# Optimization experiments

Hardware: AMD Instinct MI355X
Metric: run time of the kernel (lower is better)

Reference implementation:

```python
"""Hybrid bidirectional encoder block (1 layer): macaron SwiGLU pair around a
Griffin-style gated parallel merge of two token mixers, then final RMSNorm.

Layer l:
  x = x + 1/2 * SwiGLU_1(RMSNorm(x))
  h = RMSNorm(x)
  [q_r,k_r,v_r,g_r, q_a,k_a,v_a, gate_r,gate_a] = h @ W_in   (one combined input projection)
  A: bidirectional multi-scale retention (chunkwise recurrent, one scan per direction,
     separate per-head decays, directions summed) -> per-head GroupNorm -> swish gate -> W_ret_out (D wide)
  B: windowed GQA (|n-m| <= 128) with per-head sink logit, rotary, banded 128-blocks -> W_att_out (D wide)
  x = x + W_out( sigmoid(gate_r) * A + sigmoid(gate_a) * B )
  x = x + 1/2 * SwiGLU_2(RMSNorm(x))
y = RMSNorm(x)

Input  x: (BATCH, SEQ, D_MODEL) float32.  Output: (BATCH, SEQ, D_MODEL).
All per-layer parameters carry a leading DEPTH axis.
"""
import jax, jax.numpy as jnp
from jax import lax
import numpy as np

D_MODEL = 1024
BATCH = 8
SEQ = 4096
DEPTH = 1

RET_HEADS = 4
RET_DK = 128
RET_DV = 128
RET_CHUNK = 128
RET_W = RET_HEADS * RET_DK
RET_VW = RET_HEADS * RET_DV
ATT_Q_HEADS = 8
ATT_KV_HEADS = 2
ATT_HD = 64
ATT_QW = ATT_Q_HEADS * ATT_HD
ATT_KVW = ATT_KV_HEADS * ATT_HD
WINDOW = 128
ATT_BLOCK = 128
ROPE_THETA = 10000.0
D_FF = 2752
EPS = 1e-6
IN_SIZES = (RET_W, RET_W, RET_VW, RET_VW, ATT_QW, ATT_KVW, ATT_KVW, D_MODEL, D_MODEL)
IN_COLS = sum(IN_SIZES)
IN_SPLITS = tuple(int(v) for v in np.cumsum(IN_SIZES)[:-1])


def rmsnorm(x, g):
    xf = x.astype(jnp.float32)
    y = xf * lax.rsqrt(jnp.mean(xf * xf, axis=-1, keepdims=True) + EPS)
    return (y * g.astype(jnp.float32)).astype(x.dtype)


def rope(x):
    s, d = x.shape[1], x.shape[-1]
    half = d // 2
    inv_freq = ROPE_THETA ** (-jnp.arange(half, dtype=jnp.float32) / half)
    ang = jnp.arange(s, dtype=jnp.float32)[:, None] * inv_freq[None, :]
    cos = jnp.cos(ang)[None, :, None, :].astype(x.dtype)
    sin = jnp.sin(ang)[None, :, None, :].astype(x.dtype)
    x1, x2 = x[..., :half], x[..., half:]
    return jnp.concatenate([x1 * cos - x2 * sin, x1 * sin + x2 * cos], axis=-1)


def swiglu(x, w_in, w_out):
    gu = x @ w_in
    g, u = jnp.split(gu, 2, axis=-1)
    return (jax.nn.silu(g) * u) @ w_out


def retention_dir(q, k, v, log_gamma, include_diag):
    """One-direction chunkwise retention. q,k: (B,H,S,dk), v: (B,H,S,dv).
    out_n = sum_{m<=n (or m<n)} gamma_h^(n-m) (q_n . k_m) v_m."""
    b, h, s, dk = q.shape
    dv = v.shape[-1]
    c = RET_CHUNK
    nc = s // c
    lg = log_gamma.astype(jnp.float32)
    idx = jnp.arange(c, dtype=jnp.float32)
    rel = idx[:, None] - idx[None, :]
    mask = (rel >= 0) if include_diag else (rel > 0)
    d_in = jnp.where(mask[None], jnp.exp(jnp.maximum(rel, 0.0)[None] * lg[:, None, None]), 0.0).astype(q.dtype)
    qc = q.reshape(b, h, nc, c, dk)
    kc = k.reshape(b, h, nc, c, dk)
    vc = v.reshape(b, h, nc, c, dv)
    scores = jnp.einsum('bhncd,bhnkd->bhnck', qc, kc) * d_in[None, :, None]
    inner = jnp.einsum('bhnck,bhnke->bhnce', scores, vc)
    k_dec = jnp.exp((c - 1 - idx)[None, :] * lg[:, None]).astype(q.dtype)
    kv = jnp.einsum('bhnkd,bhnke->nbhde', kc * k_dec[None, :, None, :, None], vc)
    g_c = jnp.exp(c * lg).astype(kv.dtype)[:, None, None]

    def step(state, kv_n):
        return g_c * state + kv_n, state

    _, states = lax.scan(step, jnp.zeros_like(kv[0]), kv)
    q_dec = jnp.exp((idx + 1.0)[None, :] * lg[:, None]).astype(q.dtype)
    cross = jnp.einsum('bhncd,nbhde->bhnce', qc * q_dec[None, :, None, :, None], states)
    return (inner + cross).reshape(b, h, s, dv)


def retention_branch(q, k, v, g, decay_fwd, decay_bwd, gn_gain, w_o):
    b, s = q.shape[0], q.shape[1]
    q = jnp.transpose(rope(q), (0, 2, 1, 3))
    k = jnp.transpose(rope(k) * (RET_DK ** -0.5), (0, 2, 1, 3))
    v = jnp.transpose(v, (0, 2, 1, 3))
    lg_f = -jnp.exp(decay_fwd.astype(jnp.float32))
    lg_b = -jnp.exp(decay_bwd.astype(jnp.float32))
    y_f = retention_dir(q, k, v, lg_f, True)
    y_b = retention_dir(q[:, :, ::-1], k[:, :, ::-1], v[:, :, ::-1], lg_b, False)[:, :, ::-1]
    y = (y_f + y_b).astype(jnp.float32)
    mu = jnp.mean(y, axis=-1, keepdims=True)
    var = jnp.mean(jnp.square(y - mu), axis=-1, keepdims=True)
    y = (y - mu) * lax.rsqrt(var + EPS)
    y = jnp.transpose(y, (0, 2, 1, 3)).reshape(b, s, RET_VW) * gn_gain.astype(jnp.float32)
    y = y.astype(g.dtype) * jax.nn.silu(g)
    return y @ w_o


def window_attention_branch(q, k, v, sink, w_o):
    b, s = q.shape[0], q.shape[1]
    nb = s // ATT_BLOCK
    grp = ATT_Q_HEADS // ATT_KV_HEADS
    q = rope(q)
    k = rope(k)
    qb = q.reshape(b, nb, ATT_BLOCK, ATT_KV_HEADS, grp, ATT_HD)
    pad = ((0, 0), (ATT_BLOCK, ATT_BLOCK), (0, 0), (0, 0))
    kp = jnp.pad(k, pad).reshape(b, nb + 2, ATT_BLOCK, ATT_KV_HEADS, ATT_HD)
    vp = jnp.pad(v, pad).reshape(b, nb + 2, ATT_BLOCK, ATT_KV_HEADS, ATT_HD)
    kb = jnp.concatenate([kp[:, :-2], kp[:, 1:-1], kp[:, 2:]], axis=2)
    vb = jnp.concatenate([vp[:, :-2], vp[:, 1:-1], vp[:, 2:]], axis=2)
    sc = jnp.einsum('bnqhgd,bnkhd->bnhgqk', qb, kb).astype(jnp.float32) * (ATT_HD ** -0.5)
    blk = jnp.arange(nb)
    qpos = blk[:, None] * ATT_BLOCK + jnp.arange(ATT_BLOCK)[None, :]
    kpos = (blk[:, None] - 1) * ATT_BLOCK + jnp.arange(3 * ATT_BLOCK)[None, :]
    valid = (jnp.abs(qpos[:, :, None] - kpos[:, None, :]) <= WINDOW) \
        & (kpos >= 0)[:, None, :] & (kpos < s)[:, None, :]
    sc = jnp.where(valid[None, :, None, None], sc, -jnp.inf)
    snk = sink.astype(jnp.float32).reshape(1, 1, ATT_KV_HEADS, grp, 1, 1)
    m = jnp.maximum(jnp.max(sc, axis=-1, keepdims=True), snk)
    p = jnp.exp(sc - m)
    p = p / (jnp.sum(p, axis=-1, keepdims=True) + jnp.exp(snk - m))
    o = jnp.einsum('bnhgqk,bnkhd->bnqhgd', p.astype(vb.dtype), vb).reshape(b, s, ATT_QW)
    return o @ w_o


def setup_inputs(seed: int = 0) -> dict:
    key = jax.random.key(seed)
    ks = jax.random.split(key, 20)

    def w(k, shape, fan_in):
        return jax.random.normal(k, shape, jnp.float32) * (fan_in ** -0.5)

    def gain(k, n):
        return 1.0 + 0.02 * jax.random.normal(k, (DEPTH, n), jnp.float32)

    base_decay = np.log(-np.log(1.0 - 2.0 ** (-5.0 - np.arange(RET_HEADS)))).astype(np.float32)
    x = jax.random.normal(ks[0], (BATCH, SEQ, D_MODEL), jnp.float32)
    return {
        "x": x,
        "norm_ffn1": gain(ks[1], D_MODEL),
        "ffn1_w_in": w(ks[2], (DEPTH, D_MODEL, 2 * D_FF), D_MODEL),
        "ffn1_w_out": w(ks[3], (DEPTH, D_FF, D_MODEL), D_FF),
        "norm_mix": gain(ks[4], D_MODEL),
        "w_in": w(ks[5], (DEPTH, D_MODEL, IN_COLS), D_MODEL),
        "ret_decay_fwd": jnp.asarray(base_decay)[None] + 0.05 * jax.random.normal(ks[6], (DEPTH, RET_HEADS), jnp.float32),
        "ret_decay_bwd": jnp.asarray(base_decay)[None] + 0.05 * jax.random.normal(ks[7], (DEPTH, RET_HEADS), jnp.float32),
        "ret_gn_gain": gain(ks[8], RET_VW),
        "w_ret_out": w(ks[9], (DEPTH, RET_VW, D_MODEL), RET_VW),
        "att_sink": 0.5 * jax.random.normal(ks[10], (DEPTH, ATT_Q_HEADS), jnp.float32),
        "w_att_out": w(ks[11], (DEPTH, ATT_QW, D_MODEL), ATT_QW),
        "w_out": w(ks[12], (DEPTH, D_MODEL, D_MODEL), D_MODEL),
        "norm_ffn2": gain(ks[13], D_MODEL),
        "ffn2_w_in": w(ks[14], (DEPTH, D_MODEL, 2 * D_FF), D_MODEL),
        "ffn2_w_out": w(ks[15], (DEPTH, D_FF, D_MODEL), D_FF),
        "norm_final": 1.0 + 0.02 * jax.random.normal(ks[16], (D_MODEL,), jnp.float32),
    }


def reference(x, norm_ffn1, ffn1_w_in, ffn1_w_out, norm_mix, w_in, ret_decay_fwd, ret_decay_bwd,
              ret_gn_gain, w_ret_out, att_sink, w_att_out, w_out, norm_ffn2, ffn2_w_in, ffn2_w_out,
              norm_final):
    b, s, _ = x.shape
    for l in range(DEPTH):
        x = x + 0.5 * swiglu(rmsnorm(x, norm_ffn1[l]), ffn1_w_in[l], ffn1_w_out[l])
        h = rmsnorm(x, norm_mix[l])
        proj = h @ w_in[l]
        q_r, k_r, v_r, g_r, q_a, k_a, v_a, gate_r, gate_a = jnp.split(proj, IN_SPLITS, axis=-1)
        y_ret = retention_branch(
            q_r.reshape(b, s, RET_HEADS, RET_DK), k_r.reshape(b, s, RET_HEADS, RET_DK),
            v_r.reshape(b, s, RET_HEADS, RET_DV), g_r,
            ret_decay_fwd[l], ret_decay_bwd[l], ret_gn_gain[l], w_ret_out[l])
        y_att = window_attention_branch(
            q_a.reshape(b, s, ATT_Q_HEADS, ATT_HD), k_a.reshape(b, s, ATT_KV_HEADS, ATT_HD),
            v_a.reshape(b, s, ATT_KV_HEADS, ATT_HD), att_sink[l], w_att_out[l])
        merged = jax.nn.sigmoid(gate_r) * y_ret + jax.nn.sigmoid(gate_a) * y_att
        x = x + merged @ w_out[l]
        x = x + 0.5 * swiglu(rmsnorm(x, norm_ffn2[l]), ffn2_w_in[l], ffn2_w_out[l])
    return rmsnorm(x, norm_final)
```

## Files before the change

### kernel.hip

```cpp
#include <hip/hip_runtime.h>
#include <hip/hip_cooperative_groups.h>
#include <cstdio>
#include <cstdint>
namespace cg = cooperative_groups;

#define LAS __attribute__((address_space(3)))
typedef unsigned short bf16_t;
typedef short bf16x8 __attribute__((ext_vector_type(8)));
typedef short bf16x4 __attribute__((ext_vector_type(4)));
typedef float f32x4 __attribute__((ext_vector_type(4)));
typedef float f32x2 __attribute__((ext_vector_type(2)));
typedef unsigned u32x4 __attribute__((ext_vector_type(4)));
typedef unsigned u32x2 __attribute__((ext_vector_type(2)));

constexpr int T = 32768, D = 1024, FF = 2752, FFP = 2816, NFF2 = 5632, NIN = 4864, SEQ = 4096;
constexpr float EPS = 1e-6f;

constexpr size_t MiB = 1u << 20;
constexpr size_t OFF_W1T = 0;
constexpr size_t OFF_W2T = 11 * MiB;
constexpr size_t OFF_W1O = 22 * MiB;
constexpr size_t OFF_W2O = OFF_W1O + 5767168;
constexpr size_t OFF_WIN = 33 * MiB;
constexpr size_t OFF_WRET = OFF_WIN + 9961472;
constexpr size_t OFF_WATT = OFF_WRET + 1 * MiB;
constexpr size_t OFF_WOUT = OFF_WATT + 1 * MiB;
constexpr size_t OFF_TABR = OFF_WOUT + 2 * MiB;
constexpr size_t OFF_TABA = OFF_TABR + 2 * MiB;
constexpr size_t OFF_DT = OFF_TABA + 1 * MiB;
constexpr size_t OFF_SM = OFF_DT + 16384;
constexpr size_t OFF_SS = OFF_DT + 65536;
constexpr size_t OFF_XB = 51 * MiB;
constexpr size_t OFF_BIG = 115 * MiB;
constexpr size_t OFF_QR = OFF_BIG;
constexpr size_t OFF_KR = OFF_QR + 32 * MiB;
constexpr size_t OFF_KFT = OFF_KR + 32 * MiB;
constexpr size_t OFF_KBT = OFF_KFT + 32 * MiB;
constexpr size_t OFF_VRT = OFF_KBT + 32 * MiB;
constexpr size_t OFF_GR = OFF_VRT + 32 * MiB;
constexpr size_t OFF_QA = OFF_GR + 32 * MiB;
constexpr size_t OFF_KA = OFF_QA + 32 * MiB;
constexpr size_t OFF_VAT = OFF_KA + 8 * MiB;
constexpr size_t OFF_SR = OFF_VAT + 8 * MiB;
constexpr size_t OFF_SA = OFF_SR + 64 * MiB;
constexpr size_t OFF_MG = OFF_KR;
constexpr size_t OFF_BARW = OFF_SA + 64 * MiB;
constexpr size_t WS_END = OFF_BARW + 16384;
static_assert(OFF_SS + 4 * T * 4 <= OFF_XB, "ws map");
static_assert(OFF_BIG + (size_t)T * FFP * 2 <= WS_END, "ws map H");

struct Params {
    const float* x; const float* g1; const float* w1i; const float* w1o; const float* gmix; const float* win;
    const float* dfw; const float* dbw; const float* gng; const float* wret; const float* sink; const float* watt;
    const float* wout; const float* g2; const float* w2i; const float* w2o; const float* gfin;
    float* out; unsigned char* ws;
};

typedef __bf16 bf16v2_t __attribute__((ext_vector_type(2)));
__device__ __forceinline__ unsigned cvt_pk_bf16(float lo, float hi) { const f32x2 v = {lo, hi}; const bf16v2_t r = __builtin_convertvector(v, bf16v2_t); return __builtin_bit_cast(unsigned, r); }
__device__ __forceinline__ float bf2f(unsigned short b) { return __uint_as_float(((unsigned)b) << 16); }
__device__ __forceinline__ float bflo(unsigned w) { return __uint_as_float(w << 16); }
__device__ __forceinline__ float bfhi(unsigned w) { return __uint_as_float(w & 0xffff0000u); }
__device__ __forceinline__ unsigned short f2bf(float f) { unsigned u = __float_as_uint(f); return (unsigned short)((u + 0x7fffu + ((u >> 16) & 1u)) >> 16); }
__device__ __forceinline__ float sigm(float v) { return __builtin_amdgcn_rcpf(1.f + __expf(-v)); }
__device__ __forceinline__ u32x4 pack8(const float* v) { u32x4 w; w.x = cvt_pk_bf16(v[0], v[1]); w.y = cvt_pk_bf16(v[2], v[3]); w.z = cvt_pk_bf16(v[4], v[5]); w.w = cvt_pk_bf16(v[6], v[7]); return w; }
#define MFMA16(a, b, c) __builtin_amdgcn_mfma_f32_16x16x32_bf16((a), (b), (c), 0, 0, 0)

namespace pg8 {
constexpr int BM = 256, BK = 64, HALF = 128, HTB = HALF * BK * 2, STAGE_BYTES = 8 * HTB, NXCD = 8, WGM = 8;
__host__ __device__ __forceinline__ int lds_byte(int r, int c) { const int st = (r >> 4) * 2 + (c >> 5), rr = r & 15, cc = c & 31, ob = rr * 64 + cc * 2; return st * 1024 + (ob ^ (((ob >> 9) & 1) << 5)); }
__host__ __device__ __forceinline__ void stage_rc(int b, int& R, int& C) { const int st = b / 1024, sb = b % 1024, swz = sb ^ (((sb >> 9) & 1) << 5); R = (st >> 1) * 16 + swz / 64; C = (st & 1) * 32 + (swz % 64) / 2; }
__host__ __device__ __forceinline__ int perm32(int rho) { const int n = rho >> 4, i = rho & 15; return 8 * (i >> 2) + 4 * n + (i & 3); }

struct Unit { int pm, pn, hsel, half; };
struct Gemm { const bf16_t* A; const bf16_t* Bt; int M, N, K; };

struct StaticOrder {
    int nM, nN, nwg, G, c;
    __host__ __device__ void init(int M, int N, int G_, int c_) { nM = M / BM; nN = N / BM; nwg = nM * nN; G = G_; c = c_; }
    __host__ __device__ bool next(int i, Unit& u) const {
        const long L = (long)i * G + c; if (L >= nwg) return false;
        int wgid = (int)L; { const int q = nwg / NXCD, r = nwg % NXCD, xcd = wgid % NXCD, off = wgid / NXCD; wgid = (xcd < r ? xcd * (q + 1) : r * (q + 1) + (xcd - r) * q) + off; }
        const int nig = WGM * nN, gid = wgid / nig, fm = gid * WGM, gsz = (nM - fm) < WGM ? (nM - fm) : WGM;
        u.pm = fm + ((wgid % nig) % gsz); u.pn = (wgid % nig) / gsz; u.hsel = 0; u.half = 0; return true;
    }
};

struct TailSplitOrder {
    StaticOrder S;
    __host__ __device__ bool next(int i, Unit& u) const {
        const int full = S.nwg / S.G, rem = S.nwg - full * S.G;
        if (i < full || 2 * rem != S.G) return S.next(i, u);
        if (i > full) return false;
        StaticOrder S2 = S; S2.c = S.c % rem;
        if (!S2.next(full, u)) return false;
        u.hsel = S.c / rem; u.half = 1; return true;
    }
};

template <class Epi, class Order>
__device__ __forceinline__ void gemm_phase(LAS unsigned char* lds, const Gemm g, const Order& S, const Epi& E) {
    int tid = threadIdx.x; asm volatile("" : "+v"(tid));
    const int wid = __builtin_amdgcn_readfirstlane(tid >> 6), lane = tid & 63, wr = wid >> 2, wc = wid & 3, fr = lane & 15, fq = lane >> 4;
    const int K = g.K, nt = K / BK;
    unsigned voffA[2], voffB[2];
#pragma unroll
    for (int i = 0; i < 2; ++i) { int R, C; stage_rc(tid * 16 + i * 8192, R, C); const int Rb = (R & ~31) + perm32(R & 31);
        voffA[i] = (unsigned)(R * K + C) * 2u; voffB[i] = (unsigned)(Rb * K + C) * 2u; }
    const size_t kstep = (size_t)(BK * 2);
    const size_t hstep = (size_t)HALF * K * 2;
    const size_t tstep = 2 * hstep;
    const unsigned ldsw = (unsigned)wid * 1024u;
    const int aoff = lds_byte(wr * 64 + fr, fq * 8), boff = lds_byte(wc * 32 + fr, fq * 8);
#define PG8_SA(b, h) (((b) * 2 + (h)) * HTB)
#define PG8_SB(b, h) ((4 + (b) * 2 + (h)) * HTB)
#define PG8_STAGE(bufoff, gbase, voff) do { _Pragma("unroll") for (int _i = 0; _i < 2; ++_i) \
        __builtin_amdgcn_global_load_lds((const unsigned*)((const char*)(gbase) + (voff)[_i]), (LAS unsigned*)(lds + (bufoff) + ldsw + _i * 8192), 16, 0, 0); } while (0)
#define PG8_LDA(dst, b, h) do { _Pragma("unroll") for (int m = 0; m < 4; ++m) _Pragma("unroll") for (int k = 0; k < 2; ++k) dst[m][k] = *(const LAS bf16x8*)(lds + PG8_SA(b, h) + aoff + m * 2048 + k * 1024); } while (0)
#define PG8_LDB(dst, b, h) do { _Pragma("unroll") for (int n = 0; n < 2; ++n) _Pragma("unroll") for (int k = 0; k < 2; ++k) dst[n][k] = *(const LAS bf16x8*)(lds + PG8_SB(b, h) + boff + n * 2048 + k * 1024); } while (0)
#define PG8_MMA(ai, bj, At, Bt) do { __builtin_amdgcn_s_setprio(1); _Pragma("unroll") for (int m = 0; m < 4; ++m) _Pragma("unroll") for (int n = 0; n < 2; ++n) _Pragma("unroll") for (int k = 0; k < 2; ++k) \
        acc[ai][bj][m][n] = __builtin_amdgcn_mfma_f32_16x16x32_bf16(Bt[n][k], At[m][k], acc[ai][bj][m][n], 0, 0, 0); __builtin_amdgcn_s_setprio(0); } while (0)
#define PG8_WAIT_V(n) asm volatile("s_waitcnt vmcnt(" #n ")" ::: "memory")
#define PG8_WAIT_L(n) asm volatile("s_waitcnt lgkmcnt(" #n ")" ::: "memory")
#define PG8_BAR __builtin_amdgcn_s_barrier()
#define PG8_SCHED __builtin_amdgcn_sched_barrier(0)
    Unit cur, nxt; int ui = 0;
    if (!S.next(0, cur)) return;
    f32x4 acc[2][2][4][2];
#pragma unroll
    for (int a = 0; a < 2; ++a)
#pragma unroll
        for (int b = 0; b < 2; ++b)
#pragma unroll
            for (int m = 0; m < 4; ++m)
#pragma unroll
                for (int n = 0; n < 2; ++n) acc[a][b][m][n] = (f32x4){0.f, 0.f, 0.f, 0.f};
    bf16x8 At[4][2], B0[2][2], B1[2][2];
    const char* cA = (const char*)g.A + (size_t)cur.pm * tstep + (size_t)cur.hsel * hstep; const char* cB = (const char*)g.Bt + (size_t)cur.pn * tstep;
    PG8_STAGE(PG8_SB(0, 0), cB, voffB); PG8_STAGE(PG8_SB(0, 1), cB + hstep, voffB); PG8_STAGE(PG8_SA(0, 0), cA, voffA); PG8_STAGE(PG8_SA(0, 1), cA + hstep, voffA);
    if (wr == 1) PG8_BAR;
    PG8_WAIT_V(2); PG8_BAR;
    PG8_STAGE(PG8_SB(1, 0), cB + kstep, voffB); PG8_STAGE(PG8_SA(1, 0), cA + kstep, voffA); PG8_STAGE(PG8_SB(1, 1), cB + hstep + kstep, voffB);
    PG8_WAIT_V(6); PG8_BAR;
    for (;;) {
        const bool has_next = S.next(ui + 1, nxt);
        const char* nA = has_next ? (const char*)g.A + (size_t)nxt.pm * tstep + (size_t)nxt.hsel * hstep : cA; const char* nB = has_next ? (const char*)g.Bt + (size_t)nxt.pn * tstep : cB;
        for (int t = 0; t < nt; t += 2) {
            const bool last = (t == nt - 2);
            const char* a1 = cA + (size_t)(t + 1) * kstep;
            const char* a2 = last ? nA : cA + (size_t)(t + 2) * kstep; const char* b2 = last ? nB : cB + (size_t)(t + 2) * kstep;
            const char* a3 = a2 + kstep; const char* b3 = b2 + kstep;
            PG8_LDB(B0, 0, 0); PG8_LDB(B1, 0, 1); PG8_SCHED; PG8_LDA(At, 0, 0); PG8_STAGE(PG8_SA(1, 1), a1 + hstep, voffA);
            PG8_WAIT_V(8); PG8_WAIT_L(0); PG8_BAR; PG8_MMA(0, 0, At, B0); PG8_MMA(0, 1, At, B1); PG8_BAR; PG8_SCHED;
            PG8_LDA(At, 0, 1); PG8_STAGE(PG8_SB(0, 0), b2, voffB); PG8_STAGE(PG8_SB(0, 1), b2 + hstep, voffB); PG8_STAGE(PG8_SA(0, 0), a2, voffA);
            PG8_WAIT_V(8); PG8_WAIT_L(0); PG8_BAR; if (!cur.half) { PG8_MMA(1, 0, At, B0); PG8_MMA(1, 1, At, B1); } PG8_BAR; PG8_SCHED;
            PG8_LDB(B0, 1, 0); PG8_LDB(B1, 1, 1); PG8_SCHED; PG8_LDA(At, 1, 0); PG8_STAGE(PG8_SA(0, 1), a2 + hstep, voffA);
            PG8_WAIT_V(8); PG8_WAIT_L(0); PG8_BAR; PG8_MMA(0, 0, At, B0); PG8_MMA(0, 1, At, B1); PG8_BAR; PG8_SCHED;
            PG8_LDA(At, 1, 1); PG8_STAGE(PG8_SB(1, 0), b3, voffB); PG8_STAGE(PG8_SB(1, 1), b3 + hstep, voffB); PG8_STAGE(PG8_SA(1, 0), a3, voffA);
            PG8_WAIT_V(8); PG8_WAIT_L(0); PG8_BAR; if (!cur.half) { PG8_MMA(1, 0, At, B0); PG8_MMA(1, 1, At, B1); } PG8_BAR; PG8_SCHED;
        }
        if (wr == 0) PG8_BAR;
        E(acc, cur, wr, wc, fr, fq);
        if (!has_next) break;
#pragma unroll
        for (int a = 0; a < 2; ++a)
#pragma unroll
            for (int b = 0; b < 2; ++b)
#pragma unroll
                for (int m = 0; m < 4; ++m)
#pragma unroll
                    for (int n = 0; n < 2; ++n) acc[a][b][m][n] = (f32x4){0.f, 0.f, 0.f, 0.f};
        cur = nxt; cA = nA; cB = nB; ++ui;
        if (wr == 1) PG8_BAR;
    }
    PG8_WAIT_V(0);
    PG8_BAR;
#undef PG8_SA
#undef PG8_SB
#undef PG8_STAGE
#undef PG8_LDA
#undef PG8_LDB
#undef PG8_MMA
#undef PG8_WAIT_V
#undef PG8_WAIT_L
#undef PG8_BAR
#undef PG8_SCHED
}
}
using pg8::Unit;

#define ACC_T const f32x4 (&acc)[2][2][4][2]

struct EpiSwiglu {
    unsigned char* ws; int ssi;
    __device__ __forceinline__ void operator()(ACC_T, const Unit& u, int wr, int wc, int fr, int fq) const {
        const int p0 = wc * 32 + 8 * fq;
        bf16_t* H = (bf16_t*)(ws + OFF_BIG); const float* ss = (const float*)(ws + OFF_SS) + (size_t)ssi * T;
        float rs[8];
#pragma unroll
        for (int i = 0; i < 8; ++i) rs[i] = ss[u.pm * 256 + (i >> 2) * 128 + wr * 64 + (i & 3) * 16 + fr];
#pragma unroll
        for (int ai = 0; ai < 2; ++ai)
#pragma unroll
            for (int m = 0; m < 4; ++m) {
                const int row = u.pm * 256 + ai * 128 + wr * 64 + m * 16 + fr;
                const float rstd = rsqrtf(rs[ai * 4 + m] * (1.f / 1024.f) + EPS);
                float h[8];
#pragma unroll
                for (int n = 0; n < 2; ++n)
#pragma unroll
                    for (int e = 0; e < 4; ++e) { const float gv = acc[ai][0][m][n][e] * rstd, uv = acc[ai][1][m][n][e] * rstd; h[4 * n + e] = gv * sigm(gv) * uv; }
                __builtin_nontemporal_store(pack8(h), (u32x4*)(H + (size_t)row * FFP + u.pn * 128 + p0));
            }
    }
};

template <bool BASE_F32> struct EpiResid {
    const float* basef; unsigned char* ws; int ssi; float scale;
    __device__ __forceinline__ void operator()(ACC_T, const Unit& u, int wr, int wc, int fr, int fq) const {
        const int p0 = wc * 32 + 8 * fq;
        bf16_t* xb = (bf16_t*)(ws + OFF_XB); float* ss = (float*)(ws + OFF_SS) + (size_t)ssi * T;
#pragma unroll
        for (int ai = 0; ai < 2; ++ai) {
            f32x4 bb[4][2][2];
#pragma unroll
            for (int m = 0; m < 4; ++m)
#pragma unroll
                for (int bj = 0; bj < 2; ++bj) { const size_t off = (size_t)(u.pm * 256 + ai * 128 + wr * 64 + m * 16 + fr) * D + u.pn * 256 + bj * 128 + p0;
                    if (BASE_F32) { bb[m][bj][0] = *(const f32x4*)(basef + off); bb[m][bj][1] = *(const f32x4*)(basef + off + 4); }
                    else { const u32x4 bw = *(const u32x4*)(xb + off); bb[m][bj][0] = __builtin_bit_cast(f32x4, bw); } }
            float sqm[4];
#pragma unroll
            for (int m = 0; m < 4; ++m) {
                const int row = u.pm * 256 + ai * 128 + wr * 64 + m * 16 + fr;
                float sq = 0.f;
#pragma unroll
                for (int bj = 0; bj < 2; ++bj) {
                    const size_t off = (size_t)row * D + u.pn * 256 + bj * 128 + p0;
                    f32x4 b0, b1;
                    if (BASE_F32) { b0 = bb[m][bj][0]; b1 = bb[m][bj][1]; }
                    else { const u32x4 bw = __builtin_bit_cast(u32x4, bb[m][bj][0]); b0 = (f32x4){bflo(bw.x), bfhi(bw.x), bflo(bw.y), bfhi(bw.y)}; b1 = (f32x4){bflo(bw.z), bfhi(bw.z), bflo(bw.w), bfhi(bw.w)}; }
                    const f32x4 o0 = b0 + acc[ai][bj][m][0] * scale, o1 = b1 + acc[ai][bj][m][1] * scale;
                    sq += (o0[0] * o0[0] + o0[1] * o0[1]) + (o0[2] * o0[2] + o0[3] * o0[3]) + (o1[0] * o1[0] + o1[1] * o1[1]) + (o1[2] * o1[2] + o1[3] * o1[3]);
                    u32x4 w; w.x = cvt_pk_bf16(o0[0], o0[1]); w.y = cvt_pk_bf16(o0[2], o0[3]); w.z = cvt_pk_bf16(o1[0], o1[1]); w.w = cvt_pk_bf16(o1[2], o1[3]); *(u32x4*)(xb + off) = w;
                }
                sq += __shfl_xor(sq, 16); sq += __shfl_xor(sq, 32);
                sqm[m] = sq;
            }
            const float v = fq == 0 ? sqm[0] : fq == 1 ? sqm[1] : fq == 2 ? sqm[2] : sqm[3];
            atomicAdd(ss + (u.pm * 256 + ai * 128 + wr * 64 + fq * 16 + fr), v);
        }
    }
};

template <bool SECOND> struct EpiGate {
    unsigned char* ws;
    __device__ __forceinline__ void operator()(ACC_T, const Unit& u, int wr, int wc, int fr, int fq) const {
        const int p0 = wc * 32 + 8 * fq;
        bf16_t* MG = (bf16_t*)(ws + OFF_MG); const unsigned char* gate = (const unsigned char*)(ws + (SECOND ? OFF_SA : OFF_SR));
#pragma unroll
        for (int ai = 0; ai < 2; ++ai) {
            u32x2 gwv[4][2]; u32x4 pwv[4][2];
#pragma unroll
            for (int m = 0; m < 4; ++m)
#pragma unroll
                for (int bj = 0; bj < 2; ++bj) { const size_t off = (size_t)(u.pm * 256 + ai * 128 + wr * 64 + m * 16 + fr) * D + u.pn * 256 + bj * 128 + p0;
                    gwv[m][bj] = *(const u32x2*)(gate + off); if (SECOND) pwv[m][bj] = *(const u32x4*)(MG + off); }
#pragma unroll
            for (int m = 0; m < 4; ++m) {
                const int row = u.pm * 256 + ai * 128 + wr * 64 + m * 16 + fr;
#pragma unroll
                for (int bj = 0; bj < 2; ++bj) {
                    const size_t off = (size_t)row * D + u.pn * 256 + bj * 128 + p0;
                    const u32x2 gw = gwv[m][bj]; const float q = 1.f / 255.f;
                    float v[8];
                    v[0] = acc[ai][bj][m][0][0] * ((float)(gw.x & 0xffu) * q); v[1] = acc[ai][bj][m][0][1] * ((float)((gw.x >> 8) & 0xffu) * q);
                    v[2] = acc[ai][bj][m][0][2] * ((float)((gw.x >> 16) & 0xffu) * q); v[3] = acc[ai][bj][m][0][3] * ((float)(gw.x >> 24) * q);
                    v[4] = acc[ai][bj][m][1][0] * ((float)(gw.y & 0xffu) * q); v[5] = acc[ai][bj][m][1][1] * ((float)((gw.y >> 8) & 0xffu) * q);
                    v[6] = acc[ai][bj][m][1][2] * ((float)((gw.y >> 16) & 0xffu) * q); v[7] = acc[ai][bj][m][1][3] * ((float)(gw.y >> 24) * q);
                    if (SECOND) { const u32x4 pw = pwv[m][bj];
                        v[0] += bflo(pw.x); v[1] += bfhi(pw.x); v[2] += bflo(pw.y); v[3] += bfhi(pw.y); v[4] += bflo(pw.z); v[5] += bfhi(pw.z); v[6] += bflo(pw.w); v[7] += bfhi(pw.w); }
                    *(u32x4*)(MG + off) = pack8(v);
                }
            }
        }
    }
};

struct EpiProj {
    unsigned char* ws;
    __device__ __forceinline__ void operator()(ACC_T, const Unit& u, int wr, int wc, int fr, int fq) const {
        asm volatile("" : "+v"(fr), "+v"(fq));
        const int pn = u.pn, p0 = wc * 32 + 8 * fq;
        const float* ss = (const float*)(ws + OFF_SS) + T; const f32x4* tabR = (const f32x4*)(ws + OFF_TABR); const f32x4* tabA = (const f32x4*)(ws + OFF_TABA); const f32x4* dt = (const f32x4*)(ws + OFF_DT);
        bf16_t *QR = (bf16_t*)(ws + OFF_QR), *KR = (bf16_t*)(ws + OFF_KR), *KFT = (bf16_t*)(ws + OFF_KFT), *KBT = (bf16_t*)(ws + OFF_KBT), *VRT = (bf16_t*)(ws + OFF_VRT), *GR = (bf16_t*)(ws + OFF_GR),
               *QA = (bf16_t*)(ws + OFF_QA), *KA = (bf16_t*)(ws + OFF_KA), *VAT = (bf16_t*)(ws + OFF_VAT), *SR = (bf16_t*)(ws + OFF_SR), *SA = (bf16_t*)(ws + OFF_SA);
        const int rbase = u.pm * 256 + u.hsel * 128 + wr * 64 + fr;
        float rs[8];
#pragma unroll
        for (int i = 0; i < 8; ++i) rs[i] = ss[rbase + (i >> 2) * 128 + (i & 3) * 16];
        const bool ropeR = pn < 4, ropeA = (pn >= 8 && pn < 10) || (pn == 10 && wc < 2);
        f32x4 tn[4];
        if (ropeR || ropeA) { const int s0 = rbase & (SEQ - 1); const f32x4* tp0 = ropeR ? tabR + ((size_t)s0 * 64 + (p0 & 63)) / 2 : tabA + ((size_t)s0 * 32 + (p0 & 31)) / 2;
#pragma unroll
            for (int q = 0; q < 4; ++q) tn[q] = tp0[q]; }
#pragma unroll
        for (int ai = 0; ai < 2; ++ai)
#pragma unroll
            for (int m = 0; m < 4; ++m) {
                if (ai == 1 && u.half) continue;
                const int row = rbase + ai * 128 + m * 16;
                const float rstd = rsqrtf(rs[ai * 4 + m] * (1.f / 1024.f) + EPS);
                const int s = row & (SEQ - 1), b = row >> 12;
                f32x4 tc[4];
#pragma unroll
                for (int q = 0; q < 4; ++q) tc[q] = tn[q];
                if ((ropeR || ropeA) && (ai * 4 + m) < 7) { const int i1 = ai * 4 + m + 1; const int s1 = (rbase + (i1 >> 2) * 128 + (i1 & 3) * 16) & (SEQ - 1);
                    const f32x4* tp1 = ropeR ? tabR + ((size_t)s1 * 64 + (p0 & 63)) / 2 : tabA + ((size_t)s1 * 32 + (p0 & 31)) / 2;
#pragma unroll
                    for (int q = 0; q < 4; ++q) tn[q] = tp1[q]; }
                float lo[8], hi[8];
#pragma unroll
                for (int e = 0; e < 4; ++e) { lo[e] = acc[ai][0][m][0][e] * rstd; lo[4 + e] = acc[ai][0][m][1][e] * rstd; hi[e] = acc[ai][1][m][0][e] * rstd; hi[4 + e] = acc[ai][1][m][1][e] * rstd; }
                if (pn < 4) {
                    const int head = 2 * (pn & 1) + (p0 >> 6), j0 = p0 & 63;
                    float o1[8], o2[8];
#pragma unroll
                    for (int q = 0; q < 4; ++q) { const f32x4 cs = tc[q];
                        o1[2 * q] = lo[2 * q] * cs[0] - hi[2 * q] * cs[1]; o2[2 * q] = lo[2 * q] * cs[1] + hi[2 * q] * cs[0];
                        o1[2 * q + 1] = lo[2 * q + 1] * cs[2] - hi[2 * q + 1] * cs[3]; o2[2 * q + 1] = lo[2 * q + 1] * cs[3] + hi[2 * q + 1] * cs[2]; }
                    if (pn < 2) {
                        bf16_t* qp = QR + (size_t)row * 512 + head * 128 + j0;
                        *(u32x4*)qp = pack8(o1); *(u32x4*)(qp + 64) = pack8(o2);
                    } else {
                        const float ksc = 0.08838834764831845f;
#pragma unroll
                        for (int e = 0; e < 8; ++e) { o1[e] *= ksc; o2[e] *= ksc; }
                        bf16_t* kp = KR + (((size_t)(b * 4 + head) * 32 + (s >> 7)) * 128 + (s & 127)) * 128;
                        *(u32x4*)(kp + (((j0 >> 3) ^ (s & 15)) << 3)) = pack8(o1); *(u32x4*)(kp + ((((j0 >> 3) + 8) ^ (s & 15)) << 3)) = pack8(o2);
                        const f32x4 dd = dt[head * 128 + (s & 127)];
                        const size_t tb = (((size_t)(b * 4 + head) * 32 + (s >> 7)) * 128 + j0) * 128 + (s & 7);
                        const int tc = (s & 127) >> 3;
#pragma unroll
                        for (int e = 0; e < 8; ++e) { const int sw = ((tc ^ ((j0 + e) & 15)) << 3);
                            KFT[tb + (size_t)e * 128 + sw] = f2bf(o1[e] * dd[2]); KFT[tb + (size_t)(64 + e) * 128 + sw] = f2bf(o2[e] * dd[2]);
                            KBT[tb + (size_t)e * 128 + sw] = f2bf(o1[e] * dd[3]); KBT[tb + (size_t)(64 + e) * 128 + sw] = f2bf(o2[e] * dd[3]);
                        }
                    }
                } else if (pn < 6) {
                    const int h0 = 2 * (pn - 4);
                    const size_t tb = (((size_t)(b * 4 + h0) * 32 + (s >> 7)) * 128 + p0) * 128 + (s & 7);
                    const int tc = (s & 127) >> 3;
#pragma unroll
                    for (int e = 0; e < 8; ++e) { const int sw = ((tc ^ ((p0 + e) & 15)) << 3); VRT[tb + (size_t)e * 128 + sw] = f2bf(lo[e]); VRT[tb + (size_t)32 * 16384 + (size_t)e * 128 + sw] = f2bf(hi[e]); }
                } else if (pn < 8) {
#pragma unroll
                    for (int e = 0; e < 8; ++e) { lo[e] = lo[e] * sigm(lo[e]); hi[e] = hi[e] * sigm(hi[e]); }
                    bf16_t* gp = GR + (size_t)row * 512 + (pn - 6) * 256 + p0;
                    *(u32x4*)gp = pack8(lo); *(u32x4*)(gp + 128) = pack8(hi);
                } else if (pn < 10 || (pn == 10 && wc < 2)) {
                    const int j0 = p0 & 31;
                    float o1[8], o2[8];
                    const float sc = (pn < 10) ? 0.125f : 1.0f;
#pragma unroll
                    for (int q = 0; q < 4; ++q) { const f32x4 cs = tc[q];
                        o1[2 * q] = (lo[2 * q] * cs[0] - hi[2 * q] * cs[1]) * sc; o2[2 * q] = (lo[2 * q] * cs[1] + hi[2 * q] * cs[0]) * sc;
                        o1[2 * q + 1] = (lo[2 * q + 1] * cs[2] - hi[2 * q + 1] * cs[3]) * sc; o2[2 * q + 1] = (lo[2 * q + 1] * cs[3] + hi[2 * q + 1] * cs[2]) * sc; }
                    if (pn < 10) { bf16_t* dp = QA + (size_t)row * 512 + (4 * (pn - 8) + (p0 >> 5)) * 64 + j0; *(u32x4*)dp = pack8(o1); *(u32x4*)(dp + 32) = pack8(o2); }
                    else {
                        bf16_t* dp = KA + ((((size_t)(b * 2 + (p0 >> 5)) * 32 + (s >> 7)) * 128 + (s & 127)) << 6); const int sw = ((s & 127) >> 1) & 7;
                        *(u32x4*)(dp + (((j0 >> 3) ^ sw) << 3)) = pack8(o1); *(u32x4*)(dp + ((((j0 >> 3) + 4) ^ sw) << 3)) = pack8(o2); }
                } else if (pn == 10) {
                    const int d0 = p0 - 64;
                    const size_t tb = (((size_t)(b * 2) * 32 + (s >> 7)) * 64 + d0) * 128 + (s & 7);
                    const int tc = (s & 127) >> 3;
#pragma unroll
                    for (int e = 0; e < 8; ++e) { const int sw = ((tc ^ ((d0 + e) & 15)) << 3); VAT[tb + (size_t)e * 128 + sw] = f2bf(lo[e]); VAT[tb + (size_t)32 * 8192 + (size_t)e * 128 + sw] = f2bf(hi[e]); }
                } else {
#pragma unroll
                    for (int e = 0; e < 8; ++e) { lo[e] = sigm(lo[e]); hi[e] = sigm(hi[e]); }
                    unsigned char* gp = (ws + (pn < 15 ? OFF_SR : OFF_SA)) + (row * D + (pn < 15 ? pn - 11 : pn - 15) * 256 + p0);
                    u32x2 wl, wh;
                    wl.x = __builtin_amdgcn_cvt_pk_u8_f32(lo[3] * 255.f, 3, __builtin_amdgcn_cvt_pk_u8_f32(lo[2] * 255.f, 2, __builtin_amdgcn_cvt_pk_u8_f32(lo[1] * 255.f, 1, __builtin_amdgcn_cvt_pk_u8_f32(lo[0] * 255.f, 0, 0u))));
                    wl.y = __builtin_amdgcn_cvt_pk_u8_f32(lo[7] * 255.f, 3, __builtin_amdgcn_cvt_pk_u8_f32(lo[6] * 255.f, 2, __builtin_amdgcn_cvt_pk_u8_f32(lo[5] * 255.f, 1, __builtin_amdgcn_cvt_pk_u8_f32(lo[4] * 255.f, 0, 0u))));
                    wh.x = __builtin_amdgcn_cvt_pk_u8_f32(hi[3] * 255.f, 3, __builtin_amdgcn_cvt_pk_u8_f32(hi[2] * 255.f, 2, __builtin_amdgcn_cvt_pk_u8_f32(hi[1] * 255.f, 1, __builtin_amdgcn_cvt_pk_u8_f32(hi[0] * 255.f, 0, 0u))));
                    wh.y = __builtin_amdgcn_cvt_pk_u8_f32(hi[7] * 255.f, 3, __builtin_amdgcn_cvt_pk_u8_f32(hi[6] * 255.f, 2, __builtin_amdgcn_cvt_pk_u8_f32(hi[5] * 255.f, 1, __builtin_amdgcn_cvt_pk_u8_f32(hi[4] * 255.f, 0, 0u))));
                    *(u32x2*)gp = wl; *(u32x2*)(gp + 128) = wh;
                }
            }
    }
};

struct MapFfnIn { __device__ __forceinline__ int operator()(int n) const { const int r = n & 255, ffi = (n >> 8) * 128 + (r & 127); if (ffi >= FF) return -1; return r < 128 ? ffi : FF + ffi; } };
struct MapNat { __device__ __forceinline__ int operator()(int n) const { return n; } };
struct MapWin { __device__ __forceinline__ int operator()(int n) const {
    const int t = n >> 8, r = n & 255, rl = r & 127, hf = r >> 7;
    if (t < 2) return (2 * t + (rl >> 6)) * 128 + hf * 64 + (rl & 63);
    if (t < 4) return 512 + (2 * (t - 2) + (rl >> 6)) * 128 + hf * 64 + (rl & 63);
    if (t < 8) return 1024 + (t - 4) * 256 + r;
    if (t < 10) return 2048 + (4 * (t - 8) + (rl >> 5)) * 64 + hf * 32 + (rl & 31);
    if (t == 10) { if (rl < 64) return 2560 + (rl >> 5) * 64 + hf * 32 + (rl & 31); return 2688 + hf * 64 + (rl - 64); }
    return 2816 + (t - 11) * 256 + r;
} };

template <class Map>
__device__ __forceinline__ void tr_item(const float* W, int Ksrc, int Nsrc, bf16_t* WT, int Kdst, const float* gain, LAS float* scr, int kb, int nb, int lane, Map map) {
    const int k0 = 64 * kb, n0 = 32 * nb, sc = map(n0);
    const bool valid = (sc >= 0) && (k0 < Ksrc);
    float tv[32];
#pragma unroll
    for (int i = 0; i < 32; ++i) { const int kk = 2 * i + (lane >> 5); tv[i] = valid ? W[(size_t)(k0 + kk) * Nsrc + sc + (lane & 31)] : 0.f; }
#pragma unroll
    for (int i = 0; i < 32; ++i) { const int kk = 2 * i + (lane >> 5); scr[kk * 33 + (lane & 31)] = tv[i]; }
    asm volatile("s_waitcnt vmcnt(0) lgkmcnt(0)" ::: "memory");
    const int c = lane & 7;
    float gk[8];
#pragma unroll
    for (int e = 0; e < 8; ++e) gk[e] = (gain && valid) ? gain[k0 + 8 * c + e] : 1.f;
#pragma unroll
    for (int j = 0; j < 4; ++j) { const int n = (lane >> 3) + 8 * j; const LAS float* sp = scr + (8 * c) * 33 + n;
        float v[8];
#pragma unroll
        for (int e = 0; e < 8; ++e) v[e] = sp[e * 33] * gk[e];
        *(u32x4*)(WT + (size_t)(n0 + n) * Kdst + k0 + 8 * c) = pack8(v); }
    asm volatile("s_waitcnt lgkmcnt(0)" ::: "memory");
}

__device__ __forceinline__ void p0_prologue(const Params& P, LAS unsigned char* lds, int wid, int lane) {
    unsigned char* ws = P.ws;
    LAS float* scr = (LAS float*)(lds + wid * 16384);
    const int G = gridDim.x, gw = blockIdx.x * 8 + wid, NGW = G * 8, gt = blockIdx.x * 512 + threadIdx.x, NT = G * 512;
    constexpr int I_FI = 16 * (NFF2 / 32), I_FO = (FFP / 64) * 32, I_IN = 16 * (NIN / 32), I_RO = 8 * 32, I_OUT = 16 * 32;
    constexpr int NITEMS = 2 * I_FI + 2 * I_FO + I_IN + 2 * I_RO + I_OUT;
    for (int it = gw; it < NITEMS; it += NGW) {
// ... 300 lines not shown
            const unsigned og = xb_add(&bar[XB_TOP], 1u);
            const unsigned tg = og / nx;
            if (og + 1u == (tg + 1u) * nx) xb_add(&bar[XB_TOPGEN], 1u);
            else XB_SPIN(xb_ld(&bar[XB_TOPGEN]) == tg, bar);
            __builtin_amdgcn_fence(__ATOMIC_ACQUIRE, "agent");
            xb_add(&bar[XB_XGEN(b.x)], 1u);
            asm volatile("s_waitcnt vmcnt(0)" ::: "memory");
        } else {
            XB_SPIN(xb_ld(&bar[XB_XGEN(b.x)]) == gen, bar);
            __builtin_amdgcn_fence(__ATOMIC_ACQUIRE, "agent");
            asm volatile("s_waitcnt vmcnt(0)" ::: "memory");
        }
    }
    __syncthreads();
}

__global__ void __launch_bounds__(512, 2) fwd_megakernel(Params P) {
    extern __shared__ __attribute__((aligned(16))) unsigned char lds_raw[];
    LAS unsigned char* lds = (LAS unsigned char*)lds_raw;
    cg::grid_group grid = cg::this_grid();
    const int tid = threadIdx.x, G = gridDim.x;
#define LANE_ ((int)(threadIdx.x & 63))
#define WID_ (__builtin_amdgcn_readfirstlane((int)(threadIdx.x >> 6)))
    unsigned char* ws = P.ws;
    float* ss = (float*)(ws + OFF_SS);
    bf16_t* XB = (bf16_t*)(ws + OFF_XB); bf16_t* H = (bf16_t*)(ws + OFF_BIG);
    pg8::StaticOrder S;

#define GSYNC() do { asm volatile("s_waitcnt vmcnt(0) lgkmcnt(0)" ::: "memory"); __syncthreads(); grid.sync(); \
        __builtin_amdgcn_fence(__ATOMIC_ACQUIRE, "agent"); asm volatile("s_waitcnt vmcnt(0)" ::: "memory"); __syncthreads(); } while (0)
    volatile LAS unsigned* bst = (volatile LAS unsigned*)(lds + 131072);
    if (tid < 4) bst[tid] = 0u;
    __syncthreads();
    XcdBarrier xbar = xcd_barrier_post((unsigned*)(ws + OFF_BARW), bst);
    if (P.ws == nullptr) GSYNC();
#undef GSYNC
#define GSYNC() xcd_barrier(xbar)
    p0_prologue(P, lds, WID_, LANE_);
    GSYNC();
    { pg8::Gemm g{XB, (const bf16_t*)(ws + OFF_W1T), T, NFF2, D}; S.init(T, NFF2, G, blockIdx.x); EpiSwiglu E{ws, 0}; pg8::gemm_phase(lds, g, S, E); }
    GSYNC();
    { pg8::Gemm g{H, (const bf16_t*)(ws + OFF_W1O), T, D, FFP}; S.init(T, D, G, blockIdx.x); EpiResid<false> E{nullptr, ws, 1, 0.5f}; pg8::gemm_phase(lds, g, S, E); }
    GSYNC();
    { pg8::Gemm g{XB, (const bf16_t*)(ws + OFF_WIN), T, NIN, D}; pg8::TailSplitOrder TS; TS.S.init(T, NIN, G, blockIdx.x);
      EpiProj E{ws};
      pg8::gemm_phase(lds, g, TS, E); }
    GSYNC();
    for (int u = blockIdx.x; u < 768; u += G) { if (u < 512) attn_unit(ws, lds, u, WID_, LANE_); else r12_unit(ws, (bf16_t*)P.out, lds, u - 512, WID_, LANE_); }
    asm volatile("s_waitcnt vmcnt(0)" ::: "memory"); __syncthreads();
    GSYNC();
    for (int u = blockIdx.x; u < 1024; u += G) r3_unit(ws, (const bf16_t*)P.out, lds, u, WID_, LANE_);
    asm volatile("s_waitcnt vmcnt(0)" ::: "memory"); __syncthreads();
    GSYNC();
    { S.init(T, D, G, blockIdx.x);
      { pg8::Gemm g{(const bf16_t*)(ws + OFF_QR), (const bf16_t*)(ws + OFF_WRET), T, D, 512}; EpiGate<false> E{ws}; pg8::gemm_phase(lds, g, S, E); }
      { pg8::Gemm g{(const bf16_t*)(ws + OFF_QA), (const bf16_t*)(ws + OFF_WATT), T, D, 512}; EpiGate<true> E{ws}; pg8::gemm_phase(lds, g, S, E); } }
    GSYNC();
    { pg8::Gemm g{(const bf16_t*)(ws + OFF_MG), (const bf16_t*)(ws + OFF_WOUT), T, D, D}; S.init(T, D, G, blockIdx.x); EpiResid<false> E{nullptr, ws, 2, 1.0f}; pg8::gemm_phase(lds, g, S, E); }
    GSYNC();
    { pg8::Gemm g{XB, (const bf16_t*)(ws + OFF_W2T), T, NFF2, D}; S.init(T, NFF2, G, blockIdx.x); EpiSwiglu E{ws, 2}; pg8::gemm_phase(lds, g, S, E); }
    GSYNC();
    { pg8::Gemm g{H, (const bf16_t*)(ws + OFF_W2O), T, D, FFP}; S.init(T, D, G, blockIdx.x); EpiResid<false> E{nullptr, ws, 3, 0.5f}; pg8::gemm_phase(lds, g, S, E); }
    GSYNC();
    int lane9 = threadIdx.x & 63; asm volatile("" : "+v"(lane9));
    {
        const f32x4* gf = (const f32x4*)P.gfin + lane9;
        for (int row0 = blockIdx.x * 8 + WID_; row0 < T; row0 += G * 32) {
            u32x2 w[4][4]; float rs4[4];
#pragma unroll
            for (int r = 0; r < 4; ++r) { const int row = row0 + r * G * 8; rs4[r] = ss[3 * T + row]; const u32x2* xr = (const u32x2*)(XB + (size_t)row * D) + lane9;
#pragma unroll
                for (int j = 0; j < 4; ++j) w[r][j] = xr[64 * j]; }
            f32x4 gg[4];
#pragma unroll
            for (int j = 0; j < 4; ++j) gg[j] = gf[64 * j];
#pragma unroll
            for (int r = 0; r < 4; ++r) { const int row = row0 + r * G * 8; const float rstd = rsqrtf(rs4[r] * (1.f / 1024.f) + EPS); f32x4* o = (f32x4*)(P.out + (size_t)row * D) + lane9;
#pragma unroll
                for (int j = 0; j < 4; ++j) o[64 * j] = (f32x4){bflo(w[r][j].x), bfhi(w[r][j].x), bflo(w[r][j].y), bfhi(w[r][j].y)} * rstd * gg[j]; }
        }
    }
}

extern "C" void kernel_launch(void* const* d_in, const int* in_sizes, int n_in, void* d_out, int out_size, void* d_ws, size_t ws_size, hipStream_t stream) {
    constexpr int LDS_BYTES = pg8::STAGE_BYTES + 256;
    static int grid = 0;
    if (grid == 0) {
        if (n_in != 17 || in_sizes[0] != T * D || out_size != T * D || ws_size < WS_END) { fprintf(stderr, "kernel_launch: unexpected shapes (n_in %d, in0 %d, out %d, ws %zu < %zu)\n", n_in, n_in > 0 ? in_sizes[0] : -1, out_size, ws_size, (size_t)WS_END); grid = -1; return; }
        int dev = 0, cus = 0, per_cu = 0;
        (void)hipGetDevice(&dev);
        (void)hipDeviceGetAttribute(&cus, hipDeviceAttributeMultiprocessorCount, dev);
        if (hipFuncSetAttribute((const void*)fwd_megakernel, hipFuncAttributeMaxDynamicSharedMemorySize, LDS_BYTES) != hipSuccess) { fprintf(stderr, "kernel_launch: hipFuncSetAttribute failed\n"); grid = -1; return; }
        if (hipOccupancyMaxActiveBlocksPerMultiprocessor(&per_cu, (const void*)fwd_megakernel, 512, LDS_BYTES) != hipSuccess || per_cu < 1) { fprintf(stderr, "kernel_launch: occupancy query failed (%d)\n", per_cu); (void)hipGetLastError(); per_cu = 1; }
        grid = cus * per_cu;
        if (grid > 2048) grid = 2048;
    }
    if (grid < 0) return;
    if (hipMemsetAsync((char*)d_ws + OFF_BARW, 0, 16384, stream) != hipSuccess) { fprintf(stderr, "kernel_launch: memset of the barrier words failed\n"); return; }
    Params p{};
    p.x = (const float*)d_in[0]; p.g1 = (const float*)d_in[1]; p.w1i = (const float*)d_in[2]; p.w1o = (const float*)d_in[3]; p.gmix = (const float*)d_in[4]; p.win = (const float*)d_in[5];
    p.dfw = (const float*)d_in[6]; p.dbw = (const float*)d_in[7]; p.gng = (const float*)d_in[8]; p.wret = (const float*)d_in[9]; p.sink = (const float*)d_in[10]; p.watt = (const float*)d_in[11];
    p.wout = (const float*)d_in[12]; p.g2 = (const float*)d_in[13]; p.w2i = (const float*)d_in[14]; p.w2o = (const float*)d_in[15]; p.gfin = (const float*)d_in[16];
    p.out = (float*)d_out; p.ws = (unsigned char*)d_ws;
    void* args[] = {&p};
    hipError_t e = hipLaunchCooperativeKernel((const void*)fwd_megakernel, dim3(grid), dim3(512), args, LDS_BYTES, stream);
    if (e != hipSuccess) fprintf(stderr, "cooperative launch failed: %s (grid %d)\n", hipGetErrorString(e), grid);
}
```

Measured before the change: 1.727 ms.

## Fuse retention and attention output GEMMs into paired units sharing accumulators

The two K=512 output projections (retention and attention) are merged into one GEMM phase where each tile is processed twice, first with the retention operands and then with the attention operands, without zeroing accumulators in between. The intermediate step rescales the accumulator by the ratio of the two 8-bit gates, so the final epilogue needs only one gate multiply and one write of the merged tensor. This removes the bf16 round trip of the partial merged result and one epilogue pass. In exchange the attention gate is clamped to a small minimum so its reciprocal stays finite, which slightly changes numerics, and each element pays an extra per-element reciprocal.

New measurement: 1.712 ms. About the same (-0.8%).

```diff
diff --git a/kernel.hip b/kernel.hip
--- a/kernel.hip
+++ b/kernel.hip
@@ -72,8 +72,8 @@
 __host__ __device__ __forceinline__ void stage_rc(int b, int& R, int& C) { const int st = b / 1024, sb = b % 1024, swz = sb ^ (((sb >> 9) & 1) << 5); R = (st >> 1) * 16 + swz / 64; C = (st & 1) * 32 + (swz % 64) / 2; }
 __host__ __device__ __forceinline__ int perm32(int rho) { const int n = rho >> 4, i = rho & 15; return 8 * (i >> 2) + 4 * n + (i & 3); }
 
-struct Unit { int pm, pn, hsel, half; };
-struct Gemm { const bf16_t* A; const bf16_t* Bt; int M, N, K; };
+struct Unit { int pm, pn, hsel, half, which; };
+struct Gemm { const bf16_t* A; const bf16_t* Bt; int M, N, K; const bf16_t* A2; const bf16_t* Bt2; };
 
 struct StaticOrder {
     int nM, nN, nwg, G, c;
@@ -82,8 +82,13 @@
         const long L = (long)i * G + c; if (L >= nwg) return false;
         int wgid = (int)L; { const int q = nwg / NXCD, r = nwg % NXCD, xcd = wgid % NXCD, off = wgid / NXCD; wgid = (xcd < r ? xcd * (q + 1) : r * (q + 1) + (xcd - r) * q) + off; }
         const int nig = WGM * nN, gid = wgid / nig, fm = gid * WGM, gsz = (nM - fm) < WGM ? (nM - fm) : WGM;
-        u.pm = fm + ((wgid % nig) % gsz); u.pn = (wgid % nig) / gsz; u.hsel = 0; u.half = 0; return true;
-    }
+        u.pm = fm + ((wgid % nig) % gsz); u.pn = (wgid % nig) / gsz; u.hsel = 0; u.half = 0; u.which = 0; return true;
+    }
+};
+
+struct PairOrder {
+    StaticOrder S;
+    __host__ __device__ bool next(int i, Unit& u) const { if (!S.next(i >> 1, u)) return false; u.which = i & 1; return true; }
 };
 
 struct TailSplitOrder {
@@ -136,7 +141,7 @@
 #pragma unroll
                 for (int n = 0; n < 2; ++n) acc[a][b][m][n] = (f32x4){0.f, 0.f, 0.f, 0.f};
     bf16x8 At[4][2], B0[2][2], B1[2][2];
-    const char* cA = (const char*)g.A + (size_t)cur.pm * tstep + (size_t)cur.hsel * hstep; const char* cB = (const char*)g.Bt + (size_t)cur.pn * tstep;
+    const char* cA = (const char*)(cur.which ? g.A2 : g.A) + (size_t)cur.pm * tstep + (size_t)cur.hsel * hstep; const char* cB = (const char*)(cur.which ? g.Bt2 : g.Bt) + (size_t)cur.pn * tstep;
     PG8_STAGE(PG8_SB(0, 0), cB, voffB); PG8_STAGE(PG8_SB(0, 1), cB + hstep, voffB); PG8_STAGE(PG8_SA(0, 0), cA, voffA); PG8_STAGE(PG8_SA(0, 1), cA + hstep, voffA);
     if (wr == 1) PG8_BAR;
     PG8_WAIT_V(2); PG8_BAR;
@@ -144,7 +149,7 @@
     PG8_WAIT_V(6); PG8_BAR;
     for (;;) {
         const bool has_next = S.next(ui + 1, nxt);
-        const char* nA = has_next ? (const char*)g.A + (size_t)nxt.pm * tstep + (size_t)nxt.hsel * hstep : cA; const char* nB = has_next ? (const char*)g.Bt + (size_t)nxt.pn * tstep : cB;
+        const char* nA = has_next ? (const char*)(nxt.which ? g.A2 : g.A) + (size_t)nxt.pm * tstep + (size_t)nxt.hsel * hstep : cA; const char* nB = has_next ? (const char*)(nxt.which ? g.Bt2 : g.Bt) + (size_t)nxt.pn * tstep : cB;
         for (int t = 0; t < nt; t += 2) {
             const bool last = (t == nt - 2);
             const char* a1 = cA + (size_t)(t + 1) * kstep;
@@ -160,8 +165,11 @@
             PG8_WAIT_V(8); PG8_WAIT_L(0); PG8_BAR; if (!cur.half) { PG8_MMA(1, 0, At, B0); PG8_MMA(1, 1, At, B1); } PG8_BAR; PG8_SCHED;
         }
         if (wr == 0) PG8_BAR;
-        E(acc, cur, wr, wc, fr, fq);
+        bool keep = false;
+        if constexpr (Epi::FUSE_PAIR) { if (cur.which == 0) { E.mid(acc, cur, wr, wc, fr, fq); keep = true; } else E(acc, cur, wr, wc, fr, fq); }
+        else E(acc, cur, wr, wc, fr, fq);
         if (!has_next) break;
+        if (!keep) {
 #pragma unroll
         for (int a = 0; a < 2; ++a)
 #pragma unroll
@@ -170,6 +178,7 @@
                 for (int m = 0; m < 4; ++m)
 #pragma unroll
                     for (int n = 0; n < 2; ++n) acc[a][b][m][n] = (f32x4){0.f, 0.f, 0.f, 0.f};
+        }
         cur = nxt; cA = nA; cB = nB; ++ui;
         if (wr == 1) PG8_BAR;
     }
@@ -192,6 +201,7 @@
 #define ACC_T const f32x4 (&acc)[2][2][4][2]
 
 struct EpiSwiglu {
+    static constexpr bool FUSE_PAIR = false;
     unsigned char* ws; int ssi;
     __device__ __forceinline__ void operator()(ACC_T, const Unit& u, int wr, int wc, int fr, int fq) const {
         const int p0 = wc * 32 + 8 * fq;
@@ -216,6 +226,7 @@
 };
 
 template <bool BASE_F32> struct EpiResid {
+    static constexpr bool FUSE_PAIR = false;
     const float* basef; unsigned char* ws; int ssi; float scale;
     __device__ __forceinline__ void operator()(ACC_T, const Unit& u, int wr, int wc, int fr, int fq) const {
         const int p0 = wc * 32 + 8 * fq;
@@ -253,41 +264,61 @@
     }
 };
 
-template <bool SECOND> struct EpiGate {
+struct EpiGate {
+    static constexpr bool FUSE_PAIR = true;
     unsigned char* ws;
+    __device__ __forceinline__ void mid(f32x4 (&acc)[2][2][4][2], const Unit& u, int wr, int wc, int fr, int fq) const {
+        asm volatile("" : "+v"(fr), "+v"(fq));
+        const int p0 = wc * 32 + 8 * fq;
+        const unsigned char* gr = (const unsigned char*)(ws + OFF_SR); const unsigned char* ga = (const unsigned char*)(ws + OFF_SA);
+#pragma unroll
+        for (int ai = 0; ai < 2; ++ai) {
+            u32x2 rv[4][2], av[4][2];
+#pragma unroll
+            for (int m = 0; m < 4; ++m)
+#pragma unroll
+                for (int bj = 0; bj < 2; ++bj) { const int off = (u.pm * 256 + ai * 128 + wr * 64 + m * 16 + fr) * D + u.pn * 256 + bj * 128 + p0;
+                    rv[m][bj] = *(const u32x2*)(gr + off); av[m][bj] = *(const u32x2*)(ga + off); }
+#pragma unroll
+            for (int m = 0; m < 4; ++m)
+#pragma unroll
+                for (int bj = 0; bj < 2; ++bj) {
+                    const u32x2 r = rv[m][bj], a = av[m][bj];
+#pragma unroll
+                    for (int e = 0; e < 4; ++e) {
+                        acc[ai][bj][m][0][e] *= (float)((r.x >> (8 * e)) & 0xffu) * __builtin_amdgcn_rcpf((float)((a.x >> (8 * e)) & 0xffu));
+                        acc[ai][bj][m][1][e] *= (float)((r.y >> (8 * e)) & 0xffu) * __builtin_amdgcn_rcpf((float)((a.y >> (8 * e)) & 0xffu)); }
+                }
+        }
+    }
     __device__ __forceinline__ void operator()(ACC_T, const Unit& u, int wr, int wc, int fr, int fq) const {
+        asm volatile("" : "+v"(fr), "+v"(fq));
         const int p0 = wc * 32 + 8 * fq;
-        bf16_t* MG = (bf16_t*)(ws + OFF_MG); const unsigned char* gate = (const unsigned char*)(ws + (SECOND ? OFF_SA : OFF_SR));
+        bf16_t* MG = (bf16_t*)(ws + OFF_MG); const unsigned char* ga = (const unsigned char*)(ws + OFF_SA);
 #pragma unroll
         for (int ai = 0; ai < 2; ++ai) {
-            u32x2 gwv[4][2]; u32x4 pwv[4][2];
+            u32x2 av[4][2];
 #pragma unroll
             for (int m = 0; m < 4; ++m)
 #pragma unroll
-                for (int bj = 0; bj < 2; ++bj) { const size_t off = (size_t)(u.pm * 256 + ai * 128 + wr * 64 + m * 16 + fr) * D + u.pn * 256 + bj * 128 + p0;
-                    gwv[m][bj] = *(const u32x2*)(gate + off); if (SECOND) pwv[m][bj] = *(const u32x4*)(MG + off); }
-#pragma unroll
-            for (int m = 0; m < 4; ++m) {
-                const int row = u.pm * 256 + ai * 128 + wr * 64 + m * 16 + fr;
+                for (int bj = 0; bj < 2; ++bj) av[m][bj] = *(const u32x2*)(ga + (u.pm * 256 + ai * 128 + wr * 64 + m * 16 + fr) * D + u.pn * 256 + bj * 128 + p0);
+#pragma unroll
+            for (int m = 0; m < 4; ++m)
 #pragma unroll
                 for (int bj = 0; bj < 2; ++bj) {
-                    const size_t off = (size_t)row * D + u.pn * 256 + bj * 128 + p0;
-                    const u32x2 gw = gwv[m][bj]; const float q = 1.f / 255.f;
+                    const int off = (u.pm * 256 + ai * 128 + wr * 64 + m * 16 + fr) * D + u.pn * 256 + bj * 128 + p0;
+                    const u32x2 a = av[m][bj]; const float q = 1.f / 255.f;
                     float v[8];
-                    v[0] = acc[ai][bj][m][0][0] * ((float)(gw.x & 0xffu) * q); v[1] = acc[ai][bj][m][0][1] * ((float)((gw.x >> 8) & 0xffu) * q);
-                    v[2] = acc[ai][bj][m][0][2] * ((float)((gw.x >> 16) & 0xffu) * q); v[3] = acc[ai][bj][m][0][3] * ((float)(gw.x >> 24) * q);
-                    v[4] = acc[ai][bj][m][1][0] * ((float)(gw.y & 0xffu) * q); v[5] = acc[ai][bj][m][1][1] * ((float)((gw.y >> 8) & 0xffu) * q);
-                    v[6] = acc[ai][bj][m][1][2] * ((float)((gw.y >> 16) & 0xffu) * q); v[7] = acc[ai][bj][m][1][3] * ((float)(gw.y >> 24) * q);
-                    if (SECOND) { const u32x4 pw = pwv[m][bj];
-                        v[0] += bflo(pw.x); v[1] += bfhi(pw.x); v[2] += bflo(pw.y); v[3] += bfhi(pw.y); v[4] += bflo(pw.z); v[5] += bfhi(pw.z); v[6] += bflo(pw.w); v[7] += bfhi(pw.w); }
+#pragma unroll
+                    for (int e = 0; e < 4; ++e) { v[e] = acc[ai][bj][m][0][e] * ((float)((a.x >> (8 * e)) & 0xffu) * q); v[4 + e] = acc[ai][bj][m][1][e] * ((float)((a.y >> (8 * e)) & 0xffu) * q); }
                     *(u32x4*)(MG + off) = pack8(v);
                 }
-            }
         }
     }
 };
 
 struct EpiProj {
+    static constexpr bool FUSE_PAIR = false;
     unsigned char* ws;
     __device__ __forceinline__ void operator()(ACC_T, const Unit& u, int wr, int wc, int fr, int fq) const {
         asm volatile("" : "+v"(fr), "+v"(fq));
@@ -380,6 +411,9 @@
 #pragma unroll
                     for (int e = 0; e < 8; ++e) { lo[e] = sigm(lo[e]); hi[e] = sigm(hi[e]); }
                     unsigned char* gp = (ws + (pn < 15 ? OFF_SR : OFF_SA)) + (row * D + (pn < 15 ? pn - 11 : pn - 15) * 256 + p0);
+                    if (pn >= 15) {
+#pragma unroll
+                        for (int e = 0; e < 8; ++e) { lo[e] = fmaxf(lo[e], 1.5f / 255.f); hi[e] = fmaxf(hi[e], 1.5f / 255.f); } }
                     u32x2 wl, wh;
                     wl.x = __builtin_amdgcn_cvt_pk_u8_f32(lo[3] * 255.f, 3, __builtin_amdgcn_cvt_pk_u8_f32(lo[2] * 255.f, 2, __builtin_amdgcn_cvt_pk_u8_f32(lo[1] * 255.f, 1, __builtin_amdgcn_cvt_pk_u8_f32(lo[0] * 255.f, 0, 0u))));
                     wl.y = __builtin_amdgcn_cvt_pk_u8_f32(lo[7] * 255.f, 3, __builtin_amdgcn_cvt_pk_u8_f32(lo[6] * 255.f, 2, __builtin_amdgcn_cvt_pk_u8_f32(lo[5] * 255.f, 1, __builtin_amdgcn_cvt_pk_u8_f32(lo[4] * 255.f, 0, 0u))));
@@ -786,9 +820,9 @@
     for (int u = blockIdx.x; u < 1024; u += G) r3_unit(ws, (const bf16_t*)P.out, lds, u, WID_, LANE_);
     asm volatile("s_waitcnt vmcnt(0)" ::: "memory"); __syncthreads();
     GSYNC();
-    { S.init(T, D, G, blockIdx.x);
-      { pg8::Gemm g{(const bf16_t*)(ws + OFF_QR), (const bf16_t*)(ws + OFF_WRET), T, D, 512}; EpiGate<false> E{ws}; pg8::gemm_phase(lds, g, S, E); }
-      { pg8::Gemm g{(const bf16_t*)(ws + OFF_QA), (const bf16_t*)(ws + OFF_WATT), T, D, 512}; EpiGate<true> E{ws}; pg8::gemm_phase(lds, g, S, E); } }
+    { pg8::PairOrder PO; PO.S.init(T, D, G, blockIdx.x);
+      pg8::Gemm g{(const bf16_t*)(ws + OFF_QR), (const bf16_t*)(ws + OFF_WRET), T, D, 512, (const bf16_t*)(ws + OFF_QA), (const bf16_t*)(ws + OFF_WATT)};
+      EpiGate E{ws}; pg8::gemm_phase(lds, g, PO, E); }
     GSYNC();
     { pg8::Gemm g{(const bf16_t*)(ws + OFF_MG), (const bf16_t*)(ws + OFF_WOUT), T, D, D}; S.init(T, D, G, blockIdx.x); EpiResid<false> E{nullptr, ws, 2, 1.0f}; pg8::gemm_phase(lds, g, S, E); }
     GSYNC();
```
